# Optimization experiments

Hardware: AMD Instinct MI355X
Metric: run time of the kernel (lower is better)

## Reference

```python
"""Hybrid decoder trunk (YOCO-style dual path): Conformer-convolution layers first, then
differential-attention layers that all read ONE shared K/V computed from the residual stream
after the last convolution layer. Sandwich RMSNorm around every sub-layer, ALiBi positions,
Mamba-style SiLU output gate on every branch, no separate channel mixer.

Inputs:  x (BATCH, SEQ, D_MODEL) float32 plus per-layer parameters (see setup_inputs).
Output:  (BATCH, SEQ, D_MODEL) float32.
"""
import math
import jax, jax.numpy as jnp
from jax import lax

D_MODEL = 1024
BATCH = 16
SEQ = 2048
DEPTH = 2

N_A_LAYERS = DEPTH // 2
N_B_LAYERS = DEPTH - N_A_LAYERS
CONV_WIDTH = D_MODEL
CONV_KERNEL = 31
N_HEADS = D_MODEL // 128
HEAD_DIM = 64
V_DIM = 2 * HEAD_DIM
ATTN_WIDTH = N_HEADS * V_DIM
Q_BLOCK = 128
EPS = 1e-6


def _rms_norm(x, g):
    xf = x.astype(jnp.float32)
    y = xf * lax.rsqrt(jnp.mean(xf * xf, axis=-1, keepdims=True) + EPS)
    return (y * g.astype(jnp.float32)).astype(x.dtype)


def _layer_norm(x, g, b):
    xf = x.astype(jnp.float32)
    mu = jnp.mean(xf, axis=-1, keepdims=True)
    var = jnp.mean(jnp.square(xf - mu), axis=-1, keepdims=True)
    y = (xf - mu) * lax.rsqrt(var + EPS)
    return (y * g.astype(jnp.float32) + b.astype(jnp.float32)).astype(x.dtype)


def _alibi_slopes():
    i = jnp.arange(1, N_HEADS + 1, dtype=jnp.float32)
    return jnp.exp2(-8.0 * i / N_HEADS)


def _causal_depthwise_conv(u, w, b):
    k = w[:, None, :].astype(u.dtype)
    y = lax.conv_general_dilated(u, k, window_strides=(1,), padding=[(CONV_KERNEL - 1, 0)],
                                 dimension_numbers=("NWC", "WIO", "NWC"),
                                 feature_group_count=u.shape[-1])
    return y + b.astype(u.dtype)


def _conformer_conv_layer(x, g_pre, w_in, w_dw, b_dw, ln_g, ln_b, w_out, g_post):
    h = _rms_norm(x, g_pre)
    u = h @ w_in
    a, b, z = jnp.split(u, 3, axis=-1)
    c = a * jax.nn.sigmoid(b)
    c = _causal_depthwise_conv(c, w_dw, b_dw)
    c = jax.nn.silu(_layer_norm(c, ln_g, ln_b))
    y = (c * jax.nn.silu(z)) @ w_out
    return x + _rms_norm(y, g_post)


def _diff_attention(q, k, v, lam):
    bsz, seq = q.shape[0], q.shape[1]
    nblk = seq // Q_BLOCK
    qb = q.reshape(bsz, nblk, Q_BLOCK, N_HEADS, 2, HEAD_DIM).transpose(1, 0, 2, 3, 4, 5)
    slopes = _alibi_slopes()
    kpos = jnp.arange(seq)
    scale = HEAD_DIM ** -0.5

    def one_block(args):
        qi, blk = args
        qpos = blk * Q_BLOCK + jnp.arange(Q_BLOCK)
        dist = (qpos[:, None] - kpos[None, :]).astype(jnp.float32)
        bias = jnp.where(dist[None] >= 0, -slopes[:, None, None] * dist[None], -jnp.inf)
        s = jnp.einsum("bqhcd,bkhcd->bhcqk", qi, k, preferred_element_type=jnp.float32)
        p = jax.nn.softmax(s * scale + bias[None, :, None], axis=-1)
        attn = p[:, :, 0] - lam * p[:, :, 1]
        return jnp.einsum("bhqk,bkhe->bqhe", attn.astype(v.dtype), v)

    out = lax.map(one_block, (qb, jnp.arange(nblk)))
    return out.transpose(1, 0, 2, 3, 4).reshape(bsz, seq, N_HEADS, V_DIM)


def _diff_attn_layer(x, k, v, layer_idx, g_pre, w_in, lam_p, g_sub, w_out, g_post):
    bsz, seq = x.shape[0], x.shape[1]
    h = _rms_norm(x, g_pre)
    u = h @ w_in
    q = u[..., :2 * N_HEADS * HEAD_DIM].reshape(bsz, seq, N_HEADS, 2, HEAD_DIM)
    z = u[..., 2 * N_HEADS * HEAD_DIM:]
    lam_init = 0.8 - 0.6 * math.exp(-0.3 * layer_idx)
    lp = lam_p.astype(jnp.float32)
    lam = jnp.exp(jnp.sum(lp[0] * lp[1])) - jnp.exp(jnp.sum(lp[2] * lp[3])) + lam_init
    o = _diff_attention(q, k, v, lam)
    o = _rms_norm(o, g_sub) * (1.0 - lam_init)
    o = o.reshape(bsz, seq, ATTN_WIDTH).astype(x.dtype)
    y = (o * jax.nn.silu(z)) @ w_out
    return x + _rms_norm(y, g_post)


def setup_inputs(seed: int = 0) -> dict:
    key = jax.random.key(seed)
    ks = jax.random.split(key, 20)
    D, E, K = D_MODEL, CONV_WIDTH, CONV_KERNEL
    nA, nB = N_A_LAYERS, N_B_LAYERS
    nrm = lambda k, shape, fan: jax.random.normal(k, shape, jnp.float32) * fan ** -0.5
    gain = lambda k, shape: 1.0 + 0.02 * jax.random.normal(k, shape, jnp.float32)
    kv_cols = 2 * N_HEADS * HEAD_DIM + ATTN_WIDTH
    q_cols = 2 * N_HEADS * HEAD_DIM + ATTN_WIDTH
    return {
        "x": jax.random.normal(ks[0], (BATCH, SEQ, D), jnp.float32),
        "a_g_pre": gain(ks[1], (nA, D)),
        "a_w_in": nrm(ks[2], (nA, D, 3 * E), D),
        "a_w_dw": nrm(ks[3], (nA, K, E), K),
        "a_b_dw": 0.02 * jax.random.normal(ks[4], (nA, E), jnp.float32),
        "a_ln_g": gain(ks[5], (nA, E)),
        "a_ln_b": 0.02 * jax.random.normal(ks[6], (nA, E), jnp.float32),
        "a_w_out": nrm(ks[7], (nA, E, D), E),
        "a_g_post": gain(ks[8], (nA, D)),
        "kv_g": gain(ks[9], (D,)),
        "w_kv": nrm(ks[10], (D, kv_cols), D),
        "b_g_pre": gain(ks[11], (nB, D)),
        "b_w_in": nrm(ks[12], (nB, D, q_cols), D),
        "b_lambda": 0.1 * jax.random.normal(ks[13], (nB, 4, HEAD_DIM), jnp.float32),
        "b_g_sub": gain(ks[14], (nB, V_DIM)),
        "b_w_out": nrm(ks[15], (nB, ATTN_WIDTH, D), ATTN_WIDTH),
        "b_g_post": gain(ks[16], (nB, D)),
    }


def reference(x, a_g_pre, a_w_in, a_w_dw, a_b_dw, a_ln_g, a_ln_b, a_w_out, a_g_post,
              kv_g, w_kv, b_g_pre, b_w_in, b_lambda, b_g_sub, b_w_out, b_g_post):
    bsz, seq = x.shape[0], x.shape[1]
    k = v = None
    for l in range(DEPTH):
        if l < N_A_LAYERS:
            x = _conformer_conv_layer(x, a_g_pre[l], a_w_in[l], a_w_dw[l], a_b_dw[l],
                                      a_ln_g[l], a_ln_b[l], a_w_out[l], a_g_post[l])
        else:
            if l == N_A_LAYERS:
                kvh = _rms_norm(x, kv_g) @ w_kv
                k = kvh[..., :2 * N_HEADS * HEAD_DIM].reshape(bsz, seq, N_HEADS, 2, HEAD_DIM)
                v = kvh[..., 2 * N_HEADS * HEAD_DIM:].reshape(bsz, seq, N_HEADS, V_DIM)
            j = l - N_A_LAYERS
            x = _diff_attn_layer(x, k, v, l + 1, b_g_pre[j], b_w_in[j], b_lambda[j],
                                 b_g_sub[j], b_w_out[j], b_g_post[j])
    return x
```

## Files before the change

kernel.hip:

```cpp
#include <hip/hip_runtime.h>
#include <hip/hip_cooperative_groups.h>
#include <cstdio>
#include <cstdint>
namespace cg = cooperative_groups;
namespace pg8 {
#define PG8_LAS __attribute__((address_space(3)))
typedef unsigned short bf16_t;
typedef short bf16x8 __attribute__((ext_vector_type(8)));
typedef float f32x4 __attribute__((ext_vector_type(4)));
typedef unsigned u32x4 __attribute__((ext_vector_type(4)));
constexpr int BM = 256, BK = 64, HALF = 128, HTB = HALF * BK * 2  , STAGE_BYTES = 8 * HTB, NXCD = 8, WGM = 8;

__host__ __device__ __forceinline__ int lds_byte(int r, int c) { const int st = (r >> 4) * 2 + (c >> 5), rr = r & 15, cc = c & 31, ob = rr * 64 + cc * 2; return st * 1024 + (ob ^ (((ob >> 9) & 1) << 5)); }
__host__ __device__ __forceinline__ void stage_rc(int b, int& R, int& C) { const int st = b / 1024, sb = b % 1024, swz = sb ^ (((sb >> 9) & 1) << 5); R = (st >> 1) * 16 + swz / 64; C = (st & 1) * 32 + (swz % 64) / 2; }
__host__ __device__ __forceinline__ int perm32(int rho) { const int n = rho >> 4, i = rho & 15; return 8 * (i >> 2) + 4 * n + (i & 3); }

struct Unit { int pm, pn; };
struct Gemm { const bf16_t* A; const bf16_t* Bt; int M, N, K; };

struct StaticOrder {
    int nM, nN, nwg, G, c, rep = 1;
    __host__ __device__ void init(int M, int N, int G_, int c_) { nM = M / BM; nN = N / BM; nwg = nM * nN; G = G_; c = c_; }
    __host__ __device__ bool next(int i, Unit& u) const {
        long L = (long)i * G + c; if (L >= (long)nwg * rep) return false;
// ... 135 lines not shown
    static constexpr bool PERM = true, AFTER_DRAIN = false;
    bf16_t* O; int ldc; float scale;
    __device__ __forceinline__ void operator()(const f32x4 (&acc)[2][2][4][2], const Unit& u, int wr, int wc, int fr, int fq) const {
        const int row0 = u.pm * BM + wr * 64 + fr, col0 = u.pn * BM + wc * 32 + 8 * fq;
#pragma unroll
        for (int ai = 0; ai < 2; ++ai)
#pragma unroll
            for (int m = 0; m < 4; ++m) { bf16_t* rowp = O + (size_t)(row0 + ai * HALF + m * 16) * ldc + col0;
#pragma unroll
                for (int bj = 0; bj < 2; ++bj) { const f32x4 v0 = acc[ai][bj][m][0] * scale, v1 = acc[ai][bj][m][1] * scale;
                    u32x4 w; w.x = cvt_pk_bf16(v0[0], v0[1]); w.y = cvt_pk_bf16(v0[2], v0[3]); w.z = cvt_pk_bf16(v1[0], v1[1]); w.w = cvt_pk_bf16(v1[2], v1[3]);
                    *(u32x4*)(rowp + bj * HALF) = w; } }
    }
};
struct EpiGlu {
    static constexpr bool PERM = true, AFTER_DRAIN = false;
    bf16_t* G; bf16_t* SZ;
    __device__ __forceinline__ void operator()(const f32x4 (&acc)[2][2][4][2], const Unit& u, int wr, int wc, int fr, int fq) const {
        const int row0 = u.pm * BM + wr * 64 + fr;
        if (u.pn < 8) {
            const int col0 = u.pn * HALF + wc * 32 + 8 * fq;
#pragma unroll
            for (int ai = 0; ai < 2; ++ai)
#pragma unroll
                for (int m = 0; m < 4; ++m) { bf16_t* rowp = G + (size_t)(row0 + ai * HALF + m * 16) * 1024 + col0;
                    f32x4 v0, v1;
#pragma unroll
                    for (int j = 0; j < 4; ++j) { v0[j] = acc[ai][0][m][0][j] * sigm(acc[ai][1][m][0][j]); v1[j] = acc[ai][0][m][1][j] * sigm(acc[ai][1][m][1][j]); }
                    u32x4 w; w.x = cvt_pk_bf16(v0[0], v0[1]); w.y = cvt_pk_bf16(v0[2], v0[3]); w.z = cvt_pk_bf16(v1[0], v1[1]); w.w = cvt_pk_bf16(v1[2], v1[3]);
                    *(u32x4*)rowp = w; }
        } else {
            const int col0 = (u.pn - 8) * BM + wc * 32 + 8 * fq;
#pragma unroll
            for (int ai = 0; ai < 2; ++ai)
#pragma unroll
                for (int m = 0; m < 4; ++m) { bf16_t* rowp = SZ + (size_t)(row0 + ai * HALF + m * 16) * 1024 + col0;
#pragma unroll
                    for (int bj = 0; bj < 2; ++bj) { f32x4 v0 = acc[ai][bj][m][0], v1 = acc[ai][bj][m][1];
#pragma unroll
                        for (int j = 0; j < 4; ++j) { v0[j] = v0[j] * sigm(v0[j]); v1[j] = v1[j] * sigm(v1[j]); }
                        u32x4 w; w.x = cvt_pk_bf16(v0[0], v0[1]); w.y = cvt_pk_bf16(v0[2], v0[3]); w.z = cvt_pk_bf16(v1[0], v1[1]); w.w = cvt_pk_bf16(v1[2], v1[3]);
                        *(u32x4*)(rowp + bj * HALF) = w; } }
        }
    }
};
struct EpiKQZ {
    static constexpr bool PERM = true, AFTER_DRAIN = false;
    bf16_t* Kb; size_t seg_stride; float qscale;
    __device__ __forceinline__ void operator()(const f32x4 (&acc)[2][2][4][2], const Unit& u, int wr, int wc, int fr, int fq) const {
        const int row0 = u.pm * BM + wr * 64 + fr; const int seg = u.pn >> 2;
        bf16_t* base = Kb + (size_t)seg * seg_stride;
        const float sc = seg == 1 ? qscale : 1.f;
        const int col0 = (u.pn & 3) * BM + wc * 32 + 8 * fq;
#pragma unroll
        for (int ai = 0; ai < 2; ++ai)
#pragma unroll
            for (int m = 0; m < 4; ++m) { bf16_t* rowp = base + (size_t)(row0 + ai * HALF + m * 16) * 1024 + col0;
#pragma unroll
                for (int bj = 0; bj < 2; ++bj) { f32x4 v0 = acc[ai][bj][m][0] * sc, v1 = acc[ai][bj][m][1] * sc;
                    if (seg == 2) {
#pragma unroll
                        for (int j = 0; j < 4; ++j) { v0[j] = v0[j] * sigm(v0[j]); v1[j] = v1[j] * sigm(v1[j]); } }
                    u32x4 w; w.x = cvt_pk_bf16(v0[0], v0[1]); w.y = cvt_pk_bf16(v0[2], v0[3]); w.z = cvt_pk_bf16(v1[0], v1[1]); w.w = cvt_pk_bf16(v1[2], v1[3]);
                    *(u32x4*)(rowp + bj * HALF) = w; } }
    }
};
}

#define LAS __attribute__((address_space(3)))
typedef pg8::bf16_t bf16_t;
typedef pg8::bf16x8 bf16x8;
typedef pg8::f32x4 f32x4;
typedef pg8::u32x4 u32x4;
typedef float f32x16 __attribute__((ext_vector_type(16)));
typedef float f32x2v __attribute__((ext_vector_type(2)));
typedef unsigned u32x2 __attribute__((ext_vector_type(2)));

constexpr int BATCH = 16, SEQ = 2048, DM = 1024, MTOK = BATCH * SEQ;
constexpr int NH = 8, CK = 31;
constexpr float EPS = 1e-6f;
constexpr float LOG2E = 1.4426950408889634f;
constexpr float LAM_INIT = 0.4707130183435842f;
constexpr int NTHREADS = 512, NWAVES = 8;
constexpr int P0_NWT = 2, P4_NWT = 2;
constexpr int NRF0 = 8;
constexpr int NRF = 4;
constexpr int LDS_BYTES = 163840;
constexpr size_t MiB = 1u << 20;
constexpr size_t WS_WT1 = 0, WS_WT2 = 6 * MiB, WS_WT3 = 8 * MiB, WS_WT3V = 14 * MiB, WS_WT4 = 16 * MiB;
constexpr size_t WS_CTL = 20 * MiB, CTL_BYTES = 16384;
constexpr size_t WS_A = 32 * MiB, WS_B = 96 * MiB, WS_C = 160 * MiB, WS_F = 224 * MiB, WS_G = 288 * MiB, WS_H = 352 * MiB, WS_END = 416 * MiB;

struct Args { const float* in[17]; float* out; unsigned char* ws; int ph_lo, ph_hi; };

__device__ __forceinline__ float wave_sum(float v) {
#pragma unroll
    for (int o = 1; o < 64; o <<= 1) v += __shfl_xor(v, o);
    return v;
}
typedef __bf16 bf16x2_t __attribute__((ext_vector_type(2)));
__device__ __forceinline__ unsigned pk2(float lo, float hi) { const f32x2v v = {lo, hi}; const bf16x2_t b = __builtin_convertvector(v, bf16x2_t); return __builtin_bit_cast(unsigned, b); }
__device__ __forceinline__ float bflo(unsigned u) { return __builtin_bit_cast(float, u << 16); }
__device__ __forceinline__ float bfhi(unsigned u) { return __builtin_bit_cast(float, u & 0xffff0000u); }
#define LDS_WAIT() asm volatile("s_waitcnt lgkmcnt(0)" ::: "memory")

__device__ __forceinline__ void transpose_item(const float* W, int ldw, int col0, const float* gain, bf16_t* WT, int dst_row0, LAS float* scr, int kb, int lane) {
    const int k0 = 64 * kb;
    float wv[32];
#pragma unroll
    for (int i = 0; i < 32; ++i) { const int kk = 2 * i + (lane >> 5); wv[i] = W[(size_t)(k0 + kk) * ldw + col0 + (lane & 31)]; }
#pragma unroll
    for (int i = 0; i < 32; ++i) { const int kk = 2 * i + (lane >> 5); const float gg = gain ? gain[k0 + kk] : 1.f; scr[kk * 33 + (lane & 31)] = wv[i] * gg; }
    LDS_WAIT();
    const int c = lane & 7;
#pragma unroll
    for (int j = 0; j < 4; ++j) { const int n = (lane >> 3) + 8 * j; const LAS float* s = scr + (8 * c) * 33 + n;
        u32x4 o; o.x = pk2(s[0 * 33], s[1 * 33]); o.y = pk2(s[2 * 33], s[3 * 33]); o.z = pk2(s[4 * 33], s[5 * 33]); o.w = pk2(s[6 * 33], s[7 * 33]);
        *(u32x4*)(WT + (size_t)(dst_row0 + n) * 1024 + k0 + 8 * c) = o; }
    LDS_WAIT();
}

__device__ __forceinline__ void rms_row_to_bf16(const float* xrow, bf16_t* orow, int lane) {
    const f32x4* xr = (const f32x4*)xrow + lane;
    f32x4 v[4]; float s = 0.f;
#pragma unroll
    for (int j = 0; j < 4; ++j) { v[j] = xr[64 * j]; s += (v[j].x * v[j].x + v[j].y * v[j].y) + (v[j].z * v[j].z + v[j].w * v[j].w); }
    const float r = rsqrtf(wave_sum(s) * (1.f / DM) + EPS);
    u32x2* o8 = (u32x2*)orow + lane;
#pragma unroll
    for (int j = 0; j < 4; ++j) { u32x2 w; w.x = pk2(v[j].x * r, v[j].y * r); w.y = pk2(v[j].z * r, v[j].w * r); o8[64 * j] = w; }
}

__device__ __forceinline__ void p0_phase(const Args& a, LAS unsigned char* lds, int lane, int wave) {
    LAS float* scr = (LAS float*)(lds + wave * 16384);
    constexpr int NWT = P0_NWT, NWR = NWAVES - NWT;
    unsigned char* ws = a.ws;
    const bool is_tw = wave >= NWR;
    const int gw = is_tw ? blockIdx.x * NWT + (wave - NWR) : blockIdx.x * NWR + wave, NGW = is_tw ? gridDim.x * NWT : gridDim.x * NWR;
    if (is_tw)
    for (int it = gw; it < 4 * 512; it += NGW) {
        const int piece = it >> 9, r = it & 511, kb = r >> 5, cb = (r & 31) * 32;
        switch (piece) {
        case 0: transpose_item(a.in[2], 3072, cb, a.in[1], (bf16_t*)(ws + WS_WT1), (cb >> 7) * 256 + (cb & 127), scr, kb, lane); break;
        case 1: transpose_item(a.in[2], 3072, 1024 + cb, a.in[1], (bf16_t*)(ws + WS_WT1), (cb >> 7) * 256 + 128 + (cb & 127), scr, kb, lane); break;
        case 2: transpose_item(a.in[2], 3072, 2048 + cb, a.in[1], (bf16_t*)(ws + WS_WT1), 2048 + cb, scr, kb, lane); break;
        case 3: transpose_item(a.in[7], 1024, cb, nullptr, (bf16_t*)(ws + WS_WT2), cb, scr, kb, lane); break;
        case 4: transpose_item(a.in[10], 2048, cb, a.in[9], (bf16_t*)(ws + WS_WT3), cb, scr, kb, lane); break;
        case 5: transpose_item(a.in[10], 2048, 1024 + cb, a.in[9], (bf16_t*)(ws + WS_WT3V), cb, scr, kb, lane); break;
        case 6: transpose_item(a.in[12], 2048, cb, a.in[11], (bf16_t*)(ws + WS_WT3), 1024 + cb, scr, kb, lane); break;
        case 7: transpose_item(a.in[12], 2048, 1024 + cb, a.in[11], (bf16_t*)(ws + WS_WT3), 2048 + cb, scr, kb, lane); break;
        default: transpose_item(a.in[15], 1024, cb, nullptr, (bf16_t*)(ws + WS_WT4), cb, scr, kb, lane); break;
        }
    }
    bf16_t* xn0 = (bf16_t*)(ws + WS_A);
    if (!is_tw)
    for (int m0 = gw; m0 < MTOK; m0 += NRF0 * NGW) {
        f32x4 v[NRF0][4];
#pragma unroll
        for (int rr = 0; rr < NRF0; ++rr) { const int m = m0 + rr * NGW; if (m < MTOK) { const f32x4* xr = (const f32x4*)(a.in[0] + (size_t)m * DM) + lane;
#pragma unroll
            for (int j = 0; j < 4; ++j) v[rr][j] = __builtin_nontemporal_load(xr + 64 * j); } }
#pragma unroll
        for (int rr = 0; rr < NRF0; ++rr) { const int m = m0 + rr * NGW; if (m < MTOK) { float sq = 0.f;
#pragma unroll
            for (int j = 0; j < 4; ++j) sq += (v[rr][j].x * v[rr][j].x + v[rr][j].y * v[rr][j].y) + (v[rr][j].z * v[rr][j].z + v[rr][j].w * v[rr][j].w);
            const float r = rsqrtf(wave_sum(sq) * (1.f / DM) + EPS);
            u32x2* o8 = (u32x2*)(xn0 + (size_t)m * DM) + lane;
#pragma unroll
            for (int j = 0; j < 4; ++j) { u32x2 w; w.x = pk2(v[rr][j].x * r, v[rr][j].y * r); w.y = pk2(v[rr][j].z * r, v[rr][j].w * r); o8[64 * j] = w; } } }
    }
}

__device__ __forceinline__ void late_weights(const Args& a, LAS unsigned char* lds, int lane, int tw, int ntw_block) {
    LAS float* scr = (LAS float*)(lds + tw * 16384);
    unsigned char* ws = a.ws;
    const int gw = blockIdx.x * ntw_block + tw, NGW = gridDim.x * ntw_block;
    for (int it = 4 * 512 + gw; it < 9 * 512; it += NGW) {
        const int piece = it >> 9, r = it & 511, kb = r >> 5, cb = (r & 31) * 32;
        switch (piece) {
        case 4: transpose_item(a.in[10], 2048, cb, a.in[9], (bf16_t*)(ws + WS_WT3), cb, scr, kb, lane); break;
        case 5: transpose_item(a.in[10], 2048, 1024 + cb, a.in[9], (bf16_t*)(ws + WS_WT3V), cb, scr, kb, lane); break;
        case 6: transpose_item(a.in[12], 2048, cb, a.in[11], (bf16_t*)(ws + WS_WT3), 1024 + cb, scr, kb, lane); break;
        case 7: transpose_item(a.in[12], 2048, 1024 + cb, a.in[11], (bf16_t*)(ws + WS_WT3), 2048 + cb, scr, kb, lane); break;
        default: transpose_item(a.in[15], 1024, cb, nullptr, (bf16_t*)(ws + WS_WT4), cb, scr, kb, lane); break;
        }
    }
}

#define RS_STEP(N, MASK) { const bool up_ = (lane & (MASK)) != 0; _Pragma("unroll") for (int i_ = 0; i_ < (N) / 2; ++i_) { \
        const float keep_ = up_ ? rv[i_ + (N) / 2] : rv[i_], send_ = up_ ? rv[i_] : rv[i_ + (N) / 2]; rv[i_] = keep_ + __shfl_xor(send_, (MASK)); } }
__device__ __forceinline__ void conv_phase(LAS unsigned char* lds, const bf16_t* g, const bf16_t* sz, bf16_t* cgo,
                                           const float* wdw, const float* bdw, const float* lng, const float* lnb) {
    const int tid = threadIdx.x, lane = tid & 63, wave = tid >> 6;
    LAS float* red = (LAS float*)(lds + 131072);
    LAS float* stat = red + 128;
    f32x2v w[CK];
#pragma unroll
    for (int k = 0; k < CK; ++k) w[k] = *(const f32x2v*)(wdw + k * 1024 + 2 * tid);
    const f32x2v bb = *(const f32x2v*)(bdw + 2 * tid), lg = *(const f32x2v*)(lng + 2 * tid), lb = *(const f32x2v*)(lnb + 2 * tid);
    for (int chunk = blockIdx.x; chunk < MTOK / 128; chunk += gridDim.x) {
        const int c0 = chunk * 128, s0 = c0 & (SEQ - 1);
        __syncthreads();
        for (int id = tid; id < 62 * 128; id += NTHREADS) { const int row = id >> 7, ch = id & 127;
            u32x4 v = {0u, 0u, 0u, 0u};
            if (s0 - 30 + row >= 0) v = *(const u32x4*)(g + (size_t)(c0 - 30 + row) * 1024 + ch * 8);
            *(LAS u32x4*)(lds + row * 2048 + ch * 16) = v; }
        __syncthreads();
#pragma unroll 1
        for (int tile = 0; tile < 4; ++tile) {
            u32x4 pf[8];
            if (tile < 3) {
#pragma unroll
                for (int i = 0; i < 8; ++i) { const int id = tid + NTHREADS * i; pf[i] = __builtin_nontemporal_load((const u32x4*)(g + (size_t)(c0 + 32 + 32 * tile + (id >> 7)) * 1024 + (id & 127) * 8)); } }
#pragma unroll 1
            for (int gq = 0; gq < 4; ++gq) {
                const int rbase = (32 * tile + 8 * gq) & 63;
                f32x2v v[38];
#pragma unroll
                for (int i = 0; i < 38; ++i) { const int slot = (rbase + i) & 63; const unsigned u = *(const LAS unsigned*)(lds + slot * 2048 + tid * 4); v[i] = (f32x2v){bflo(u), bfhi(u)}; }
                unsigned zz[8];
#pragma unroll
                for (int tt = 0; tt < 8; ++tt) zz[tt] = *(const unsigned*)(sz + (size_t)(c0 + 32 * tile + gq * 8 + tt) * 1024 + 2 * tid);
                f32x2v cv[8];
#pragma unroll
                for (int tt = 0; tt < 8; ++tt) { f32x2v acc = bb;
#pragma unroll
                    for (int k = 0; k < CK; ++k) acc = __builtin_elementwise_fma(w[k], v[tt + k], acc);
                    cv[tt] = acc; }
                float rv[16];
#pragma unroll
                for (int tt = 0; tt < 8; ++tt) { rv[2 * tt] = cv[tt].x + cv[tt].y; rv[2 * tt + 1] = cv[tt].x * cv[tt].x + cv[tt].y * cv[tt].y; }
                RS_STEP(16, 32) RS_STEP(8, 16) RS_STEP(4, 8) RS_STEP(2, 4)
                rv[0] += __shfl_xor(rv[0], 2); rv[0] += __shfl_xor(rv[0], 1);
                if ((lane & 3) == 0) red[wave * 16 + (lane >> 2)] = rv[0];
                __syncthreads();
                if (tid < 8) { float s = 0.f, q = 0.f;
#pragma unroll
                    for (int ww = 0; ww < 8; ++ww) { s += red[ww * 16 + 2 * tid]; q += red[ww * 16 + 2 * tid + 1]; }
                    const float mu = s * (1.f / 1024.f), var = fmaxf(q * (1.f / 1024.f) - mu * mu, 0.f);
                    stat[2 * tid] = mu; stat[2 * tid + 1] = rsqrtf(var + EPS); }
                __syncthreads();
#pragma unroll
                for (int tt = 0; tt < 8; ++tt) { const float mu = stat[2 * tt], rs = stat[2 * tt + 1];
                    float n0 = (cv[tt].x - mu) * rs * lg.x + lb.x, n1 = (cv[tt].y - mu) * rs * lg.y + lb.y;
                    n0 = n0 * pg8::sigm(n0) * bflo(zz[tt]); n1 = n1 * pg8::sigm(n1) * bfhi(zz[tt]);
                    *(unsigned*)(cgo + (size_t)(c0 + 32 * tile + gq * 8 + tt) * 1024 + 2 * tid) = pk2(n0, n1); }
            }
            if (tile < 3) {
#pragma unroll
                for (int i = 0; i < 8; ++i) { const int id = tid + NTHREADS * i; const int slot = (62 + 32 * tile + (id >> 7)) & 63;
                    *(LAS u32x4*)(lds + slot * 2048 + (id & 127) * 16) = pf[i]; }
                __syncthreads();
            }
        }
    }
}

template <bool FIRST>
__device__ __forceinline__ void resid_phase(const float* xin, const bf16_t* xinb, const bf16_t* y, const float* gpost, float* xout, bf16_t* x1b, bf16_t* xn, int lane, int gw, int NGW) {
    f32x4 gp[4];
#pragma unroll
    for (int j = 0; j < 4; ++j) gp[j] = ((const f32x4*)gpost)[lane + 64 * j];
    for (int m0 = gw; m0 < MTOK; m0 += NRF * NGW) {
        f32x4 xv[NRF][4], yv[NRF][4]; float s[NRF];
#pragma unroll
        for (int rr = 0; rr < NRF; ++rr) s[rr] = 0.f;
#pragma unroll
        for (int rr = 0; rr < NRF; ++rr) { const int m = m0 + rr * NGW; if (m < MTOK) {
            const u32x2* yr = (const u32x2*)(y + (size_t)m * DM) + lane;
            if (FIRST) { const f32x4* xr = (const f32x4*)(xin + (size_t)m * DM) + lane;
#pragma unroll
                for (int j = 0; j < 4; ++j) xv[rr][j] = __builtin_nontemporal_load(xr + 64 * j); }
            else { const u32x2* xr = (const u32x2*)(xinb + (size_t)m * DM) + lane;
#pragma unroll
                for (int j = 0; j < 4; ++j) { const u32x2 u = __builtin_nontemporal_load(xr + 64 * j); xv[rr][j] = (f32x4){bflo(u.x), bfhi(u.x), bflo(u.y), bfhi(u.y)}; } }
#pragma unroll
            for (int j = 0; j < 4; ++j) { const u32x2 u = __builtin_nontemporal_load(yr + 64 * j); yv[rr][j] = (f32x4){bflo(u.x), bfhi(u.x), bflo(u.y), bfhi(u.y)}; } } }
#pragma unroll
        for (int rr = 0; rr < NRF; ++rr) { const int m = m0 + rr * NGW; if (m < MTOK) {
#pragma unroll
            for (int j = 0; j < 4; ++j) s[rr] += (yv[rr][j].x * yv[rr][j].x + yv[rr][j].y * yv[rr][j].y) + (yv[rr][j].z * yv[rr][j].z + yv[rr][j].w * yv[rr][j].w);
            const float r = rsqrtf(wave_sum(s[rr]) * (1.f / DM) + EPS);
            float s1 = 0.f;
#pragma unroll
            for (int j = 0; j < 4; ++j) { xv[rr][j] = xv[rr][j] + yv[rr][j] * r * gp[j];
                s1 += (xv[rr][j].x * xv[rr][j].x + xv[rr][j].y * xv[rr][j].y) + (xv[rr][j].z * xv[rr][j].z + xv[rr][j].w * xv[rr][j].w); }
            if (FIRST) {
                const float r1 = rsqrtf(wave_sum(s1) * (1.f / DM) + EPS);
                u32x2* o8 = (u32x2*)(xn + (size_t)m * DM) + lane; u32x2* b8 = (u32x2*)(x1b + (size_t)m * DM) + lane;
#pragma unroll
                for (int j = 0; j < 4; ++j) { u32x2 w; w.x = pk2(xv[rr][j].x * r1, xv[rr][j].y * r1); w.y = pk2(xv[rr][j].z * r1, xv[rr][j].w * r1); o8[64 * j] = w;
                    u32x2 wb; wb.x = pk2(xv[rr][j].x, xv[rr][j].y); wb.y = pk2(xv[rr][j].z, xv[rr][j].w); b8[64 * j] = wb; }
            } else {
                f32x4* xo = (f32x4*)(xout + (size_t)m * DM) + lane;
#pragma unroll
                for (int j = 0; j < 4; ++j) __builtin_nontemporal_store(xv[rr][j], xo + 64 * j);
            } } }
    }
}
#define XB_TMO      128
#define XB_XCNT(j)  (256  + 64 * (j))
#define XB_XSUB(j)  (1280 + 64 * (j))
#define XB_XGEN(j)  (2304 + 64 * (j))
#define XB_TOP      3328
#define XB_TOPGEN   3392
#define XCD_BAR_WORDS 3456
#define XB_SPIN_CAP (1u << 18)

__device__ __forceinline__ unsigned xb_ld(unsigned* p)              { return __hip_atomic_load(p, __ATOMIC_RELAXED, __HIP_MEMORY_SCOPE_AGENT); }
__device__ __forceinline__ unsigned xb_add(unsigned* p, unsigned v) { return __hip_atomic_fetch_add(p, v, __ATOMIC_RELAXED, __HIP_MEMORY_SCOPE_AGENT); }
__device__ __forceinline__ unsigned xb_xcc_id() { return (unsigned)__builtin_amdgcn_s_getreg((3 << 11) | 20) & 0xFu; }
#define XB_SPIN(cond, bar) do { unsigned _sp = 0; while (cond) { __builtin_amdgcn_s_sleep(1); \
    if ((++_sp & 255u) == 0u) { if (xb_ld(&(bar)[XB_TMO])) break; if (_sp > XB_SPIN_CAP) { atomicAdd(&(bar)[XB_TMO], 1u); break; } } } } while (0)

struct XcdBarrier {
    unsigned* bar; unsigned x, nloc, nx;
};

__device__ __forceinline__ void xcd_barrier_complete(unsigned* bar, unsigned x, unsigned& nloc, unsigned& nx) {
    const unsigned G = gridDim.x * gridDim.y * gridDim.z;
    unsigned sum, cnt, mine, sp = 0u;
    for (;;) {
        sum = 0u; cnt = 0u; mine = 0u;
#pragma unroll
        for (unsigned j = 0; j < 16; ++j) { const unsigned c = xb_ld(&bar[XB_XCNT(j)]); sum += c; cnt += (c > 0u) ? 1u : 0u; mine = (j == x) ? c : mine; }
        if (sum == G) break;
        __builtin_amdgcn_s_sleep(1);
        if ((++sp & 255u) == 0u) { if (xb_ld(&bar[XB_TMO])) break; if (sp > XB_SPIN_CAP) { atomicAdd(&bar[XB_TMO], 1u); break; } }
    }
    nloc = mine > 0u ? mine : 1u; nx = cnt > 0u ? cnt : 1u;
}

__device__ __forceinline__ void xcd_barrier(const XcdBarrier& b) {
    asm volatile("s_waitcnt vmcnt(0)" ::: "memory");
    __syncthreads();
    if (threadIdx.x == 0) {
        unsigned* bar = b.bar;
        __builtin_amdgcn_s_waitcnt(0);
        const unsigned nloc = b.nloc, nx = b.nx;
        const unsigned old = xb_add(&bar[XB_XSUB(b.x)], 1u);
        const unsigned gen = old / nloc;
        if (old + 1u == (gen + 1u) * nloc) {
            __builtin_amdgcn_fence(__ATOMIC_RELEASE, "agent");
            asm volatile("s_waitcnt vmcnt(0)" ::: "memory");
            const unsigned og = xb_add(&bar[XB_TOP], 1u);
            const unsigned tg = og / nx;
            if (og + 1u == (tg + 1u) * nx) xb_add(&bar[XB_TOPGEN], 1u);
            else XB_SPIN(xb_ld(&bar[XB_TOPGEN]) == tg, bar);
            __builtin_amdgcn_fence(__ATOMIC_ACQUIRE, "agent");
            xb_add(&bar[XB_XGEN(b.x)], 1u);
            asm volatile("s_waitcnt vmcnt(0)" ::: "memory");
        } else {
            XB_SPIN(xb_ld(&bar[XB_XGEN(b.x)]) == gen, bar);
            __builtin_amdgcn_fence(__ATOMIC_ACQUIRE, "agent");
            asm volatile("s_waitcnt vmcnt(0)" ::: "memory");
        }
    }
    __syncthreads();
}
__device__ __forceinline__ XcdBarrier xcd_barrier_init(unsigned* bar, volatile LAS unsigned* tmp) {
    XcdBarrier b; b.bar = bar; b.x = xb_xcc_id();
    if (threadIdx.x == 0) { (void)xb_add(&bar[XB_XCNT(b.x)], 1u); unsigned nloc, nx; xcd_barrier_complete(bar, b.x, nloc, nx); tmp[0] = nloc; tmp[1] = nx; }
    __syncthreads();
    b.nloc = (unsigned)__builtin_amdgcn_readfirstlane((int)tmp[0]); b.nx = (unsigned)__builtin_amdgcn_readfirstlane((int)tmp[1]);
    __syncthreads();
    return b;
}


constexpr int KT_BYTES = 64 * 256, VT_BYTES = 128 * 128, NBUF = 3, LDS_VOFF = NBUF * KT_BYTES, LDS_QOFF = NBUF * (KT_BYTES + VT_BYTES);
typedef short v4i16_t __attribute__((ext_vector_type(4)));
__device__ __forceinline__ v4i16_t vtr16(const LAS unsigned char* p) { return __builtin_amdgcn_ds_read_tr16_b64_v4i16((LAS v4i16_t*)p); }
__device__ __forceinline__ int pi32(int i) { return (i & ~12) | ((i & 4) << 1) | ((i & 8) >> 1); }
__device__ __forceinline__ float hmax32(float v) { auto rr = __builtin_amdgcn_permlane32_swap(__float_as_uint(v), __float_as_uint(v), false, false); return fmaxf(__uint_as_float(rr[0]), __uint_as_float(rr[1])); }
__device__ __forceinline__ float hsum32(float v) { auto rr = __builtin_amdgcn_permlane32_swap(__float_as_uint(v), __float_as_uint(v), false, false); return __uint_as_float(rr[0]) + __uint_as_float(rr[1]); }
// ... 125 lines not shown
                    const int sub = 2 * kt + st;
                    if (sub < nsub_w) {
                        const float cb = sl2 * (float)(sub * 32 - qpos);
                        attn_sub<true>(O, qlds, mrun, lrun, kptr, vptr, buf * KT_BYTES + st * 8192, buf * VT_BYTES + st * 8192, cinit, cb, j32, hi, sub == nsub_w - 1);
                    }
                }
            }
        }
    }
    asm volatile("s_waitcnt lgkmcnt(0)\n\ts_barrier" ::: "memory");
#undef WAIT_BAR
#undef DMAT
    const float inv0 = 1.f / hsum32(lrun[0]), k1 = -lam / hsum32(lrun[1]);
    float ss = 0.f;
#pragma unroll
    for (int dt = 0; dt < 4; ++dt)
#pragma unroll
        for (int r = 0; r < 16; ++r) { const float o = O[0][dt][r] * inv0 + O[1][dt][r] * k1; O[0][dt][r] = o; ss += o * o; }
    const float rs = rsqrtf(hsum32(ss) * (1.f / 128.f) + EPS) * (1.f - LAM_INIT);
    int hie = hi, qpe = qpos; asm volatile("" : "+v"(hie), "+v"(qpe));
    const size_t orow = (tokbase + qpe) * 1024 + h * 128;
#pragma unroll
    for (int dt = 0; dt < 4; ++dt)
#pragma unroll
        for (int rq = 0; rq < 4; ++rq) { const int dv = 32 * dt + 8 * rq + 4 * hie;
            const f32x4 gs = *(const f32x4*)(gsub + dv); const u32x2 zz = *(const u32x2*)(Zs + orow + dv);
            u32x2 w; w.x = pk2(O[0][dt][4 * rq] * rs * gs.x * bflo(zz.x), O[0][dt][4 * rq + 1] * rs * gs.y * bfhi(zz.x));
            w.y = pk2(O[0][dt][4 * rq + 2] * rs * gs.z * bflo(zz.y), O[0][dt][4 * rq + 3] * rs * gs.w * bfhi(zz.y));
            *(u32x2*)(og + orow + dv) = w; }
}

__device__ __forceinline__ void attn_phase(LAS unsigned char* lds, const bf16_t* Qb, const bf16_t* Kb, const bf16_t* VT, const bf16_t* Zs, bf16_t* og, const float* gsub, float lam) {
    for (int vb = blockIdx.x; vb < 256; vb += gridDim.x) {
        const int bh = vb & 127, half = vb >> 7;
#pragma unroll 1
        for (int ui = 0; ui < 4; ++ui) {
            const int qb = half == 0 ? (ui == 0 ? 7 : ui == 1 ? 0 : ui == 2 ? 5 : 2) : (ui == 0 ? 6 : ui == 1 ? 1 : ui == 2 ? 4 : 3);
            attn_unit(lds, bh >> 3, bh & 7, qb, Qb, Kb, VT, Zs, og, gsub, lam);
        }
    }
}

#ifndef REP_PH
#define REP_PH -1
#endif
#ifndef REP_N
#define REP_N 1
#endif
#define NREP(k) ((k) == REP_PH ? REP_N : 1)
#ifndef N_CG_SYNC
#define N_CG_SYNC 0
#endif
#ifndef MK_MULTI
#define MK_MULTI 0
#endif
__global__ void __launch_bounds__(NTHREADS, 2) yoco_fwd(Args a) {
    extern __shared__ __attribute__((aligned(16))) unsigned char lds_raw[];
    LAS unsigned char* lds = (LAS unsigned char*)lds_raw;
    cg::grid_group grid = cg::this_grid();
    const int tid = threadIdx.x, lane = tid & 63, wave = __builtin_amdgcn_readfirstlane(tid >> 6);
    const int lo = a.ph_lo, hi = a.ph_hi;
    const XcdBarrier xbar = xcd_barrier_init((unsigned*)(a.ws + WS_CTL), (volatile LAS unsigned*)lds);
    unsigned char* ws = a.ws;
    bf16_t* SA = (bf16_t*)(ws + WS_A); bf16_t* SB = (bf16_t*)(ws + WS_B); bf16_t* SC = (bf16_t*)(ws + WS_C); bf16_t* SF = (bf16_t*)(ws + WS_F); bf16_t* SG = (bf16_t*)(ws + WS_G); bf16_t* SH = (bf16_t*)(ws + WS_H);
#define IN(k) (lo <= (k) && (k) < hi)
#define SEAM(k) do { if (IN(k) && IN((k) + 1)) { if ((k) < N_CG_SYNC) grid.sync(); else xcd_barrier(xbar); } } while (0)
    if (lo > hi) grid.sync();
    if (IN(0)) { for (int rep = 0; rep < NREP(0); ++rep) p0_phase(a, lds, lane, wave); }
    SEAM(0);
    if (IN(1)) {
        pg8::Gemm g{SA, (const bf16_t*)(ws + WS_WT1), MTOK, 3072, 1024}; pg8::StaticOrder S; S.init(MTOK, 3072, gridDim.x, blockIdx.x); S.rep = NREP(1);
        pg8::EpiGlu E{SB, SC};
        pg8::gemm_phase<pg8::EpiGlu, pg8::StaticOrder, true, true>(lds, g, S, E);
    }
    SEAM(1);
    if (IN(2)) { for (int rep = 0; rep < NREP(2); ++rep) conv_phase(lds, SB, SC, SA, a.in[3], a.in[4], a.in[5], a.in[6]); }
    SEAM(2);
    if (IN(3)) {
        pg8::Gemm g{SA, (const bf16_t*)(ws + WS_WT2), MTOK, 1024, 1024}; pg8::StaticOrder S; S.init(MTOK, 1024, gridDim.x, blockIdx.x); S.rep = NREP(3);
        pg8::EpiPlain E{SB, 1024, 1.f};
        pg8::gemm_phase<pg8::EpiPlain, pg8::StaticOrder, true, true>(lds, g, S, E);
    }
    SEAM(3);
    if (IN(4)) {
        constexpr int NR4 = NWAVES - P4_NWT;
        if (wave >= NR4) late_weights(a, lds, lane, wave - NR4, P4_NWT);
        else resid_phase<true>(a.in[0], nullptr, SB, a.in[8], nullptr, SH, SA, lane, (int)blockIdx.x * NR4 + wave, (int)gridDim.x * NR4);
    }
    SEAM(4);
    if (IN(5)) {
        {
            static_assert(WS_WT3V == WS_WT3 + (size_t)3072 * 1024 * 2 && WS_G - WS_F == WS_C - WS_B, "K|Q|Z|V weights contiguous, output slots equally spaced");
            pg8::Gemm g{SA, (const bf16_t*)(ws + WS_WT3), MTOK, 4096, 1024}; pg8::StaticOrder S; S.init(MTOK, 4096, gridDim.x, blockIdx.x); S.rep = NREP(5);
            pg8::EpiKQZ E{SB, (size_t)(WS_C - WS_B) / 2, 0.125f * LOG2E};   static_assert(WS_C - WS_B == WS_F - WS_C, "K|Q|Z slots equally spaced");
            pg8::gemm_phase<pg8::EpiKQZ, pg8::StaticOrder, true, true>(lds, g, S, E);
        }
    }
    SEAM(5);
    if (IN(6)) {
        const float* lp = a.in[13];
        const float sa = wave_sum(lp[lane] * lp[64 + lane]), sb = wave_sum(lp[128 + lane] * lp[192 + lane]);
        const float lam = expf(sa) - expf(sb) + LAM_INIT;
        for (int rep = 0; rep < NREP(6); ++rep) attn_phase(lds, SC, SB, SG, SF, SA, a.in[14], lam);
    }
    SEAM(6);
    if (IN(7)) {
        pg8::Gemm g{SA, (const bf16_t*)(ws + WS_WT4), MTOK, 1024, 1024}; pg8::StaticOrder S; S.init(MTOK, 1024, gridDim.x, blockIdx.x);
        pg8::EpiPlain E{SB, 1024, 1.f};
        pg8::gemm_phase<pg8::EpiPlain, pg8::StaticOrder, true, true>(lds, g, S, E);
    }
    SEAM(7);
    if (IN(8)) { resid_phase<false>(nullptr, SH, SB, a.in[16], a.out, nullptr, nullptr, lane, (int)blockIdx.x * NWAVES + wave, (int)gridDim.x * NWAVES); }
#undef IN
#undef SEAM
}

extern "C" void kernel_launch(void* const* d_in, const int* in_sizes, int n_in, void* d_out, int out_size, void* d_ws, size_t ws_size, hipStream_t stream) {
    static int grid = 0;
    if (grid == 0) {
        if (n_in != 17 || in_sizes[0] != MTOK * DM || out_size != MTOK * DM || ws_size < WS_END) {
            fprintf(stderr, "kernel_launch: unexpected shapes (n_in %d in0 %d out %d ws %zu)\n", n_in, n_in > 0 ? in_sizes[0] : -1, out_size, ws_size); grid = -1; return; }
        int dev = 0, cus = 0, per_cu = 0;
        hipGetDevice(&dev);
        hipDeviceGetAttribute(&cus, hipDeviceAttributeMultiprocessorCount, dev);
        if (hipFuncSetAttribute((const void*)yoco_fwd, hipFuncAttributeMaxDynamicSharedMemorySize, LDS_BYTES) != hipSuccess) fprintf(stderr, "kernel_launch: hipFuncSetAttribute failed\n");
        if (hipOccupancyMaxActiveBlocksPerMultiprocessor(&per_cu, (const void*)yoco_fwd, NTHREADS, LDS_BYTES) != hipSuccess || per_cu < 1) {
            fprintf(stderr, "kernel_launch: occupancy query says %d blocks/CU\n", per_cu); per_cu = 1; }
        (void)hipGetLastError();
        grid = cus * per_cu; if (grid > 256) grid = 256;
        fprintf(stderr, "kernel_launch: grid %d (cus %d, per_cu %d)\n", grid, cus, per_cu);
    }
    if (grid < 0) return;
    if (hipMemsetAsync((char*)d_ws + WS_CTL, 0, CTL_BYTES, stream) != hipSuccess) fprintf(stderr, "kernel_launch: memset of the barrier words failed\n");
    Args a{};
    for (int i = 0; i < 17; ++i) a.in[i] = (const float*)d_in[i];
    a.out = (float*)d_out; a.ws = (unsigned char*)d_ws;
#if MK_MULTI
    for (int p = 0; p < 9; ++p) { a.ph_lo = p; a.ph_hi = p + 1; hipLaunchKernelGGL(yoco_fwd, dim3(grid), dim3(NTHREADS), LDS_BYTES, stream, a); }
#else
    a.ph_lo = 0; a.ph_hi = 9;
    void* args[] = {&a};
    hipError_t e = hipLaunchCooperativeKernel((const void*)yoco_fwd, dim3(grid), dim3(NTHREADS), args, LDS_BYTES, stream);
    if (e != hipSuccess) fprintf(stderr, "cooperative launch failed: %s (grid %d)\n", hipGetErrorString(e), grid);
#endif
}
```

Before: 1.050 ms.

## Drop bf16 residual copy via per-row RMS scale; move all weight transposes up front

The first residual phase now writes only the normalized bf16 activations plus one float per row holding the inverse RMS factor. It no longer also writes a separate bf16 copy of the residual stream. The final residual phase rebuilds x1 by multiplying the normalized values by that stored scale, and the K/Q/Z GEMM reads the normalized buffer directly. The late weight transposes (attention and output weights) move into phase 0, so phase 4 can use all waves for the residual/norm work. The aim is to save a full-size activation write and read, at the cost of a heavier phase 0 and a small rounding difference in how x1 is reconstructed.

New measurement: 1.042 ms. No clear change (-0.8%).

```diff
diff --git a/kernel.hip b/kernel.hip
--- a/kernel.hip
+++ b/kernel.hip
@@ -241,12 +241,12 @@
 constexpr float LOG2E = 1.4426950408889634f;
 constexpr float LAM_INIT = 0.4707130183435842f;
 constexpr int NTHREADS = 512, NWAVES = 8;
-constexpr int P0_NWT = 2, P4_NWT = 2;
 constexpr int NRF0 = 8;
 constexpr int NRF = 4;
 constexpr int LDS_BYTES = 163840;
 constexpr size_t MiB = 1u << 20;
 constexpr size_t WS_WT1 = 0, WS_WT2 = 6 * MiB, WS_WT3 = 8 * MiB, WS_WT3V = 14 * MiB, WS_WT4 = 16 * MiB;
+constexpr size_t WS_RS = 21 * MiB;
 constexpr size_t WS_CTL = 20 * MiB, CTL_BYTES = 16384;
 constexpr size_t WS_A = 32 * MiB, WS_B = 96 * MiB, WS_C = 160 * MiB, WS_F = 224 * MiB, WS_G = 288 * MiB, WS_H = 352 * MiB, WS_END = 416 * MiB;
 
@@ -292,12 +292,12 @@
 
 __device__ __forceinline__ void p0_phase(const Args& a, LAS unsigned char* lds, int lane, int wave) {
     LAS float* scr = (LAS float*)(lds + wave * 16384);
-    constexpr int NWT = P0_NWT, NWR = NWAVES - NWT;
+    constexpr int NWT = 2, NWR = NWAVES - NWT;
     unsigned char* ws = a.ws;
     const bool is_tw = wave >= NWR;
     const int gw = is_tw ? blockIdx.x * NWT + (wave - NWR) : blockIdx.x * NWR + wave, NGW = is_tw ? gridDim.x * NWT : gridDim.x * NWR;
     if (is_tw)
-    for (int it = gw; it < 4 * 512; it += NGW) {
+    for (int it = gw; it < 9 * 512; it += NGW) {
         const int piece = it >> 9, r = it & 511, kb = r >> 5, cb = (r & 31) * 32;
         switch (piece) {
         case 0: transpose_item(a.in[2], 3072, cb, a.in[1], (bf16_t*)(ws + WS_WT1), (cb >> 7) * 256 + (cb & 127), scr, kb, lane); break;
@@ -327,22 +327,6 @@
             u32x2* o8 = (u32x2*)(xn0 + (size_t)m * DM) + lane;
 #pragma unroll
             for (int j = 0; j < 4; ++j) { u32x2 w; w.x = pk2(v[rr][j].x * r, v[rr][j].y * r); w.y = pk2(v[rr][j].z * r, v[rr][j].w * r); o8[64 * j] = w; } } }
-    }
-}
-
-__device__ __forceinline__ void late_weights(const Args& a, LAS unsigned char* lds, int lane, int tw, int ntw_block) {
-    LAS float* scr = (LAS float*)(lds + tw * 16384);
-    unsigned char* ws = a.ws;
-    const int gw = blockIdx.x * ntw_block + tw, NGW = gridDim.x * ntw_block;
-    for (int it = 4 * 512 + gw; it < 9 * 512; it += NGW) {
-        const int piece = it >> 9, r = it & 511, kb = r >> 5, cb = (r & 31) * 32;
-        switch (piece) {
-        case 4: transpose_item(a.in[10], 2048, cb, a.in[9], (bf16_t*)(ws + WS_WT3), cb, scr, kb, lane); break;
-        case 5: transpose_item(a.in[10], 2048, 1024 + cb, a.in[9], (bf16_t*)(ws + WS_WT3V), cb, scr, kb, lane); break;
-        case 6: transpose_item(a.in[12], 2048, cb, a.in[11], (bf16_t*)(ws + WS_WT3), 1024 + cb, scr, kb, lane); break;
-        case 7: transpose_item(a.in[12], 2048, 1024 + cb, a.in[11], (bf16_t*)(ws + WS_WT3), 2048 + cb, scr, kb, lane); break;
-        default: transpose_item(a.in[15], 1024, cb, nullptr, (bf16_t*)(ws + WS_WT4), cb, scr, kb, lane); break;
-        }
     }
 }
 
@@ -416,7 +400,8 @@
 }
 
 template <bool FIRST>
-__device__ __forceinline__ void resid_phase(const float* xin, const bf16_t* xinb, const bf16_t* y, const float* gpost, float* xout, bf16_t* x1b, bf16_t* xn, int lane, int gw, int NGW) {
+__device__ __forceinline__ void resid_phase(const float* xin, const bf16_t* xinb, const bf16_t* y, const float* gpost, float* xout, float* rscale, bf16_t* xn, int lane, int wave) {
+    const int gw = blockIdx.x * NWAVES + wave, NGW = gridDim.x * NWAVES;
     f32x4 gp[4];
 #pragma unroll
     for (int j = 0; j < 4; ++j) gp[j] = ((const f32x4*)gpost)[lane + 64 * j];
@@ -430,9 +415,9 @@
             if (FIRST) { const f32x4* xr = (const f32x4*)(xin + (size_t)m * DM) + lane;
 #pragma unroll
                 for (int j = 0; j < 4; ++j) xv[rr][j] = __builtin_nontemporal_load(xr + 64 * j); }
-            else { const u32x2* xr = (const u32x2*)(xinb + (size_t)m * DM) + lane;
-#pragma unroll
-                for (int j = 0; j < 4; ++j) { const u32x2 u = __builtin_nontemporal_load(xr + 64 * j); xv[rr][j] = (f32x4){bflo(u.x), bfhi(u.x), bflo(u.y), bfhi(u.y)}; } }
+            else { const u32x2* xr = (const u32x2*)(xinb + (size_t)m * DM) + lane; const float rsc = rscale[m];
+#pragma unroll
+                for (int j = 0; j < 4; ++j) { const u32x2 u = __builtin_nontemporal_load(xr + 64 * j); xv[rr][j] = (f32x4){bflo(u.x), bfhi(u.x), bflo(u.y), bfhi(u.y)} * rsc; } }
 #pragma unroll
             for (int j = 0; j < 4; ++j) { const u32x2 u = __builtin_nontemporal_load(yr + 64 * j); yv[rr][j] = (f32x4){bflo(u.x), bfhi(u.x), bflo(u.y), bfhi(u.y)}; } } }
 #pragma unroll
@@ -446,10 +431,10 @@
                 s1 += (xv[rr][j].x * xv[rr][j].x + xv[rr][j].y * xv[rr][j].y) + (xv[rr][j].z * xv[rr][j].z + xv[rr][j].w * xv[rr][j].w); }
             if (FIRST) {
                 const float r1 = rsqrtf(wave_sum(s1) * (1.f / DM) + EPS);
-                u32x2* o8 = (u32x2*)(xn + (size_t)m * DM) + lane; u32x2* b8 = (u32x2*)(x1b + (size_t)m * DM) + lane;
-#pragma unroll
-                for (int j = 0; j < 4; ++j) { u32x2 w; w.x = pk2(xv[rr][j].x * r1, xv[rr][j].y * r1); w.y = pk2(xv[rr][j].z * r1, xv[rr][j].w * r1); o8[64 * j] = w;
-                    u32x2 wb; wb.x = pk2(xv[rr][j].x, xv[rr][j].y); wb.y = pk2(xv[rr][j].z, xv[rr][j].w); b8[64 * j] = wb; }
+                u32x2* o8 = (u32x2*)(xn + (size_t)m * DM) + lane;
+                if (lane == 0) rscale[m] = 1.f / r1;
+#pragma unroll
+                for (int j = 0; j < 4; ++j) { u32x2 w; w.x = pk2(xv[rr][j].x * r1, xv[rr][j].y * r1); w.y = pk2(xv[rr][j].z * r1, xv[rr][j].w * r1); o8[64 * j] = w; }
             } else {
                 f32x4* xo = (f32x4*)(xout + (size_t)m * DM) + lane;
 #pragma unroll
@@ -741,16 +726,12 @@
         pg8::gemm_phase<pg8::EpiPlain, pg8::StaticOrder, true, true>(lds, g, S, E);
     }
     SEAM(3);
-    if (IN(4)) {
-        constexpr int NR4 = NWAVES - P4_NWT;
-        if (wave >= NR4) late_weights(a, lds, lane, wave - NR4, P4_NWT);
-        else resid_phase<true>(a.in[0], nullptr, SB, a.in[8], nullptr, SH, SA, lane, (int)blockIdx.x * NR4 + wave, (int)gridDim.x * NR4);
-    }
+    if (IN(4)) { for (int rep = 0; rep < NREP(4); ++rep) resid_phase<true>(a.in[0], nullptr, SB, a.in[8], nullptr, (float*)(ws + WS_RS), SH, lane, wave); }
     SEAM(4);
     if (IN(5)) {
         {
             static_assert(WS_WT3V == WS_WT3 + (size_t)3072 * 1024 * 2 && WS_G - WS_F == WS_C - WS_B, "K|Q|Z|V weights contiguous, output slots equally spaced");
-            pg8::Gemm g{SA, (const bf16_t*)(ws + WS_WT3), MTOK, 4096, 1024}; pg8::StaticOrder S; S.init(MTOK, 4096, gridDim.x, blockIdx.x); S.rep = NREP(5);
+            pg8::Gemm g{SH, (const bf16_t*)(ws + WS_WT3), MTOK, 4096, 1024}; pg8::StaticOrder S; S.init(MTOK, 4096, gridDim.x, blockIdx.x); S.rep = NREP(5);
             pg8::EpiKQZ E{SB, (size_t)(WS_C - WS_B) / 2, 0.125f * LOG2E};   static_assert(WS_C - WS_B == WS_F - WS_C, "K|Q|Z slots equally spaced");
             pg8::gemm_phase<pg8::EpiKQZ, pg8::StaticOrder, true, true>(lds, g, S, E);
         }
@@ -769,7 +750,7 @@
         pg8::gemm_phase<pg8::EpiPlain, pg8::StaticOrder, true, true>(lds, g, S, E);
     }
     SEAM(7);
-    if (IN(8)) { resid_phase<false>(nullptr, SH, SB, a.in[16], a.out, nullptr, nullptr, lane, (int)blockIdx.x * NWAVES + wave, (int)gridDim.x * NWAVES); }
+    if (IN(8)) { resid_phase<false>(nullptr, SH, SB, a.in[16], a.out, (float*)(ws + WS_RS), nullptr, lane, wave); }
 #undef IN
 #undef SEAM
 }
```
